# Kernel optimization log

Hardware: AMD Instinct MI355X
Metric: run time of the kernel (lower is better)

## Reference

```python
"""Hybrid diffusion / flow-matching backbone: 2 post-norm (DeepNorm) layers over latent tokens with an un-noised context prefix.

Inputs:
  x      (BATCH, SEQ, D_MODEL)     noisy latent tokens, flattened grid (row = t // GRID_W, col = t % GRID_W)
  c      (BATCH, D_MODEL)          per-sample conditioning (timestep + pooled condition)
  ctx    (BATCH, CTX_LEN, D_MODEL) context tokens (plain sequence, no position)
  c_ctx  (D_MODEL,)                learned constant conditioning vector for context tokens
  + stacked per-layer parameters.
Output: latent stream (BATCH, SEQ, D_MODEL).

Even layers: multi-head latent attention (A) and QK-normed grouped-query attention with 2-D axial rotary (B)
as parallel head groups sharing one combined input projection, a SiLU gate path, and one output projection.
Odd layers: FNet-style Fourier mixing (C) per channel group with a SiLU gate path and output projection.
Every layer: x <- LayerNorm(alpha * x + gate_adaLN * mixer(adaLN(x))).
"""
import jax, jax.numpy as jnp
from jax import lax
import numpy as np

D_MODEL = 2048
BATCH = 2
SEQ = 8192
DEPTH = 2

GRID_W = 64
CTX_LEN = 256
ROPE_THETA = 10000.0
Q_BLOCK = 128
LN_EPS = 1e-6
RMS_EPS = 1e-6

A_HEADS = 8
A_Q_LORA = 768
A_KV_LORA = 512
A_NOPE = 128
A_ROPE = 64
A_V = 128
A_SCALE = (A_NOPE + A_ROPE) ** -0.5
B_HEADS = 8
B_KV_HEADS = 2
B_GROUP = B_HEADS // B_KV_HEADS
B_HEAD_DIM = 128
B_SCALE = B_HEAD_DIM ** -0.5
A_WIDTH = A_HEADS * A_V
B_WIDTH = B_HEADS * B_HEAD_DIM
ATTN_WIDTH = A_WIDTH + B_WIDTH
ATTN_IN = A_Q_LORA + A_KV_LORA + A_ROPE + B_WIDTH + 2 * B_KV_HEADS * B_HEAD_DIM + ATTN_WIDTH
C_EXPAND = 2
C_WIDTH = C_EXPAND * D_MODEL
C_GROUPS = 16
C_GROUP_DIM = C_WIDTH // C_GROUPS

N_EVEN = (DEPTH + 1) // 2
N_ODD = DEPTH // 2
DEEPNORM_ALPHA = (2.0 * DEPTH) ** 0.25
DEEPNORM_BETA = (8.0 * DEPTH) ** -0.25


def layer_norm(x):
    xf = x.astype(jnp.float32)
    mu = jnp.mean(xf, axis=-1, keepdims=True)
    var = jnp.mean(jnp.square(xf - mu), axis=-1, keepdims=True)
    return ((xf - mu) * lax.rsqrt(var + LN_EPS)).astype(x.dtype)


def rms_norm(x, g):
    xf = x.astype(jnp.float32)
    y = xf * lax.rsqrt(jnp.mean(xf * xf, axis=-1, keepdims=True) + RMS_EPS)
    return (y * g.astype(jnp.float32)).astype(x.dtype)


def axial_rope_angles(rows, rot_dim):
    r, col = jnp.meshgrid(jnp.arange(rows), jnp.arange(GRID_W), indexing="ij")
    r = r.reshape(-1).astype(jnp.float32)
    col = col.reshape(-1).astype(jnp.float32)
    n_freq = rot_dim // 4
    inv = ROPE_THETA ** (-jnp.arange(n_freq, dtype=jnp.float32) / n_freq)
    return jnp.concatenate([r[:, None] * inv, col[:, None] * inv], axis=-1)


def apply_rope(x, ang):
    cos = jnp.cos(ang)[None, :, None, :]
    sin = jnp.sin(ang)[None, :, None, :]
    xf = x.astype(jnp.float32).reshape(*x.shape[:-1], -1, 2)
    x1, x2 = xf[..., 0], xf[..., 1]
    out = jnp.stack([x1 * cos - x2 * sin, x1 * sin + x2 * cos], axis=-1)
    return out.reshape(x.shape).astype(x.dtype)


def block_attention(q, k, v, scale):
    b, s, g, r, dk = q.shape
    nblk = s // Q_BLOCK
    qb = jnp.moveaxis(q.reshape(b, nblk, Q_BLOCK, g, r, dk), 1, 0)

    def one_block(qi):
        sc = jnp.einsum("bqgrd,bkgd->bgrqk", qi, k, preferred_element_type=jnp.float32) * scale
        p = jax.nn.softmax(sc, axis=-1).astype(v.dtype)
        return jnp.einsum("bgrqk,bkge->bqgre", p, v)

    out = lax.map(one_block, qb)
    return jnp.moveaxis(out, 0, 1).reshape(b, s, g, r, v.shape[-1])


def attn_project(h, w_in, wq_b, q_lora_g, kv_lora_g, wkv_b, qn_g, kn_g):
    b, l, _ = h.shape
    splits = np.cumsum([A_Q_LORA, A_KV_LORA, A_ROPE, B_WIDTH,
                        B_KV_HEADS * B_HEAD_DIM, B_KV_HEADS * B_HEAD_DIM]).tolist()
    z = h @ w_in
    c_q, c_kv, k_pe, q_b, k_b, v_b, gate = jnp.split(z, splits, axis=-1)
    q_a = (rms_norm(c_q, q_lora_g) @ wq_b).reshape(b, l, A_HEADS, A_NOPE + A_ROPE)
    kv_a = (rms_norm(c_kv, kv_lora_g) @ wkv_b).reshape(b, l, A_HEADS, A_NOPE + A_V)
    q_nope, q_pe = q_a[..., :A_NOPE], q_a[..., A_NOPE:]
    k_nope, v_a = kv_a[..., :A_NOPE], kv_a[..., A_NOPE:]
    k_pe = k_pe.reshape(b, l, 1, A_ROPE)
    q_b = rms_norm(q_b.reshape(b, l, B_HEADS, B_HEAD_DIM), qn_g)
    k_b = rms_norm(k_b.reshape(b, l, B_KV_HEADS, B_HEAD_DIM), kn_g)
    v_b = v_b.reshape(b, l, B_KV_HEADS, B_HEAD_DIM)
    return q_nope, q_pe, k_nope, k_pe, v_a, q_b, k_b, v_b, gate


def mla_qk(q_nope, q_pe, k_nope, k_pe):
    b, l, h, _ = q_nope.shape
    q = jnp.concatenate([q_nope, q_pe], axis=-1)[:, :, :, None, :]
    k = jnp.concatenate([k_nope, jnp.broadcast_to(k_pe, (b, l, h, A_ROPE))], axis=-1)
    return q, k


def gated_out(y_a, y_b, gate, w_out):
    b, l = y_a.shape[:2]
    y = jnp.concatenate([y_a.reshape(b, l, A_WIDTH), y_b.reshape(b, l, B_WIDTH)], axis=-1)
    return (y * jax.nn.silu(gate)) @ w_out


def attention_mixer(h_lat, h_ctx, ang_a, ang_b, w_in, wq_b, q_lora_g, kv_lora_g, wkv_b,
                    qn_g, kn_g, w_out, with_ctx_queries):
    b, s, _ = h_lat.shape
    lqn, lqp, lkn, lkp, lva, lqb, lkb, lvb, lgate = attn_project(
        h_lat, w_in, wq_b, q_lora_g, kv_lora_g, wkv_b, qn_g, kn_g)
    cqn, cqp, ckn, ckp, cva, cqb, ckb, cvb, cgate = attn_project(
        h_ctx, w_in, wq_b, q_lora_g, kv_lora_g, wkv_b, qn_g, kn_g)
    lqp, lkp = apply_rope(lqp, ang_a), apply_rope(lkp, ang_a)
    lqb, lkb = apply_rope(lqb, ang_b), apply_rope(lkb, ang_b)
    lq_a, lk_a = mla_qk(lqn, lqp, lkn, lkp)
    cq_a, ck_a = mla_qk(cqn, cqp, ckn, ckp)
    k_a_all = jnp.concatenate([ck_a, lk_a], axis=1)
    v_a_all = jnp.concatenate([cva, lva], axis=1)
    k_b_all = jnp.concatenate([ckb, lkb], axis=1)
    v_b_all = jnp.concatenate([cvb, lvb], axis=1)
    y_a = block_attention(lq_a, k_a_all, v_a_all, A_SCALE)
    y_b = block_attention(lqb.reshape(b, s, B_KV_HEADS, B_GROUP, B_HEAD_DIM), k_b_all, v_b_all, B_SCALE)
    out_lat = gated_out(y_a, y_b, lgate, w_out)
    out_ctx = None
    if with_ctx_queries:
        lc = h_ctx.shape[1]
        yc_a = block_attention(cq_a, ck_a, cva, A_SCALE)
        yc_b = block_attention(cqb.reshape(b, lc, B_KV_HEADS, B_GROUP, B_HEAD_DIM), ckb, cvb, B_SCALE)
        out_ctx = gated_out(yc_a, yc_b, cgate, w_out)
    return out_lat, out_ctx


def fourier_mixer(h, w_in, w_out):
    b, l, _ = h.shape
    u, gate = jnp.split(h @ w_in, 2, axis=-1)
    ug = u.reshape(b, l, C_GROUPS, C_GROUP_DIM).astype(jnp.float32)
    f = jnp.fft.fft2(ug, axes=(1, 3), norm="ortho").real.astype(h.dtype)
    y = f.reshape(b, l, C_WIDTH) * jax.nn.silu(gate)
    return y @ w_out


def modulation(cvec, ada_w, ada_b):
    m = jax.nn.silu(cvec) @ ada_w + ada_b
    return jnp.split(m, 3, axis=-1)


def modulate(x, shift, scale):
    return layer_norm(x) * (1.0 + scale) + shift


def post_norm(x, out, gate, g, bias):
    return layer_norm(DEEPNORM_ALPHA * x + gate * out) * g + bias


def setup_inputs(seed: int = 0) -> dict:
    key = jax.random.key(seed)
    ks = jax.random.split(key, 24)

    def nrm(k, shape, s):
        return jax.random.normal(k, shape, jnp.float32) * s

    def gain(k, shape):
        return 1.0 + 0.02 * jax.random.normal(k, shape, jnp.float32)

    return {
        "x": nrm(ks[0], (BATCH, SEQ, D_MODEL), 1.0),
        "c": nrm(ks[1], (BATCH, D_MODEL), 1.0),
        "ctx": nrm(ks[2], (BATCH, CTX_LEN, D_MODEL), 1.0),
        "c_ctx": nrm(ks[3], (D_MODEL,), 1.0),
        "ada_w": nrm(ks[4], (DEPTH, D_MODEL, 3 * D_MODEL), 0.5 * D_MODEL ** -0.5),
        "ada_b": nrm(ks[5], (DEPTH, 3 * D_MODEL), 0.01),
        "ln_g": gain(ks[6], (DEPTH, D_MODEL)),
        "ln_b": nrm(ks[7], (DEPTH, D_MODEL), 0.01),
        "w_in_attn": nrm(ks[8], (N_EVEN, D_MODEL, ATTN_IN), D_MODEL ** -0.5),
        "wq_b": nrm(ks[9], (N_EVEN, A_Q_LORA, A_HEADS * (A_NOPE + A_ROPE)), A_Q_LORA ** -0.5),
        "q_lora_norm": gain(ks[10], (N_EVEN, A_Q_LORA)),
        "kv_lora_norm": gain(ks[11], (N_EVEN, A_KV_LORA)),
        "wkv_b": nrm(ks[12], (N_EVEN, A_KV_LORA, A_HEADS * (A_NOPE + A_V)), A_KV_LORA ** -0.5),
        "q_norm_b": gain(ks[13], (N_EVEN, B_HEAD_DIM)),
        "k_norm_b": gain(ks[14], (N_EVEN, B_HEAD_DIM)),
        "w_out_attn": nrm(ks[15], (N_EVEN, ATTN_WIDTH, D_MODEL), DEEPNORM_BETA * ATTN_WIDTH ** -0.5),
        "w_in_fourier": nrm(ks[16], (N_ODD, D_MODEL, 2 * C_WIDTH), D_MODEL ** -0.5),
        "w_out_fourier": nrm(ks[17], (N_ODD, C_WIDTH, D_MODEL), DEEPNORM_BETA * C_WIDTH ** -0.5),
    }


def reference(x, c, ctx, c_ctx, ada_w, ada_b, ln_g, ln_b, w_in_attn, wq_b, q_lora_norm,
              kv_lora_norm, wkv_b, q_norm_b, k_norm_b, w_out_attn, w_in_fourier, w_out_fourier):
    rows = x.shape[1] // GRID_W
    ang_a = axial_rope_angles(rows, A_ROPE)
    ang_b = axial_rope_angles(rows, B_HEAD_DIM)
    xc = ctx
    for i in range(DEPTH):
        j = i // 2
        ctx_needed = i < DEPTH - 1
        sh_l, sc_l, g_l = [m[:, None, :] for m in modulation(c, ada_w[i], ada_b[i])]
        h_lat = modulate(x, sh_l, sc_l)
        o_ctx = None
        g_c = None
        if i % 2 == 0:
            sh_c, sc_c, g_c = modulation(c_ctx, ada_w[i], ada_b[i])
            h_ctx = modulate(xc, sh_c, sc_c)
            o_lat, o_ctx = attention_mixer(
                h_lat, h_ctx, ang_a, ang_b, w_in_attn[j], wq_b[j], q_lora_norm[j],
                kv_lora_norm[j], wkv_b[j], q_norm_b[j], k_norm_b[j], w_out_attn[j], ctx_needed)
        else:
            o_lat = fourier_mixer(h_lat, w_in_fourier[j], w_out_fourier[j])
            if ctx_needed:
                sh_c, sc_c, g_c = modulation(c_ctx, ada_w[i], ada_b[i])
                o_ctx = fourier_mixer(modulate(xc, sh_c, sc_c), w_in_fourier[j], w_out_fourier[j])
        x = post_norm(x, o_lat, g_l, ln_g[i], ln_b[i])
        if ctx_needed:
            xc = post_norm(xc, o_ctx, g_c, ln_g[i], ln_b[i])
    return x
```

## Files before the change

kernel.hip:

```cpp
#include <hip/hip_runtime.h>
#include <hip/hip_cooperative_groups.h>
#include <cstdio>
#include <cstdint>
namespace cg = cooperative_groups;

#ifndef MK_MULTI
#define MK_MULTI 0
#endif
#ifndef PHMASK
#define PHMASK 0xffff
#endif
#define PH_ON(n) ((PHMASK >> (n)) & 1)

typedef unsigned short bf16_t;
typedef short bf16x8 __attribute__((ext_vector_type(8)));
typedef short s16x4 __attribute__((ext_vector_type(4)));
typedef float f32x4 __attribute__((ext_vector_type(4)));
typedef float f32x16 __attribute__((ext_vector_type(16)));
typedef unsigned u32x4 __attribute__((ext_vector_type(4)));
typedef unsigned u32x2 __attribute__((ext_vector_type(2)));
#define LAS __attribute__((address_space(3)))

constexpr int DM = 2048, NB = 2, SEQ = 8192, CTX = 256, NLAT = NB * SEQ, NTOK = NLAT + NB * CTX, LKV = SEQ + CTX;
constexpr int ZW = 3072;
constexpr int NWI = 5120;
constexpr float ALPHA = 1.4142135623730951f;
constexpr int NPH = 14;
constexpr int LDS_BYTES = 131072;

constexpr size_t al256(size_t x) { return (x + 255) / 256 * 256; }
constexpr size_t OFF_WI = 0;
constexpr size_t OFF_WQ = OFF_WI + (size_t)NWI * 2048 * 2;
constexpr size_t OFF_WKV = OFF_WQ + (size_t)1536 * 768 * 2;
constexpr size_t OFF_WO = OFF_WKV + (size_t)2048 * 512 * 2;
constexpr size_t OFF_WFU = OFF_WO + (size_t)2048 * 2048 * 2;
constexpr size_t OFF_WFG = OFF_WFU + (size_t)4096 * 2048 * 2;
constexpr size_t OFF_WOF = OFF_WFG + (size_t)4096 * 2048 * 2;
constexpr size_t OFF_WUB = OFF_WOF + (size_t)2048 * 4096 * 2;
constexpr size_t OFF_TT = OFF_WUB + (size_t)2048 * 4096 * 2;
constexpr size_t OFF_TRIG = OFF_TT + (size_t)256 * 256 * 2;
constexpr size_t OFF_MOD = OFF_TRIG + (size_t)1024 * 2048 * 2;
constexpr size_t OFF_L = al256(OFF_MOD + (size_t)2 * 3 * 6144 * 4);
constexpr size_t OFF_H = OFF_L;
constexpr size_t OFF_CQN = OFF_H;
constexpr size_t OFF_CKVN = OFF_CQN + (size_t)NLAT * 768 * 2;
constexpr size_t OFF_Z = OFF_H + (size_t)NTOK * 2048 * 2;
constexpr size_t OFF_SG0 = OFF_Z + (size_t)NTOK * ZW * 2;
constexpr size_t OFF_QB = OFF_SG0 + (size_t)NLAT * 2048 * 2;
constexpr size_t OFF_KB = OFF_QB + (size_t)NLAT * 1024 * 2;
constexpr size_t OFF_VB = OFF_KB + (size_t)NB * 2 * LKV * 128 * 2;
constexpr size_t OFF_KPE = OFF_VB + (size_t)NB * 2 * LKV * 128 * 2;
constexpr size_t OFF_QA = OFF_KPE + (size_t)NB * LKV * 64 * 2;
constexpr size_t OFF_KA = OFF_QA + (size_t)NLAT * 1536 * 2;
constexpr size_t OFF_VA = OFF_KA + (size_t)NB * 8 * LKV * 128 * 2;
constexpr size_t END0 = OFF_VA + (size_t)NB * 8 * LKV * 128 * 2;
constexpr int NZS = 33024;
constexpr size_t OFF_ZS = OFF_L;
constexpr size_t OFF_H1 = OFF_ZS;
constexpr size_t OFF_PT = OFF_ZS + (size_t)NZS * 2048 * 2;
constexpr size_t OFF_XR = OFF_PT;
constexpr size_t OFF_XR128 = OFF_XR + (size_t)NLAT * 2048 * 2;
constexpr size_t OFF_SG = OFF_PT + (size_t)4096 * NLAT * 2;
constexpr size_t END1 = OFF_SG + (size_t)NLAT * 4096 * 2;
constexpr size_t WS_NEED = END0 > END1 ? END0 : END1;

struct Params {
    const float *x, *c, *ctx, *c_ctx, *ada_w, *ada_b, *ln_g, *ln_b, *w_in_attn, *wq_b, *q_lora_g, *kv_lora_g, *wkv_b, *qn_g, *kn_g, *w_out_attn, *w_in_f, *w_out_f;
    float* out; unsigned char* ws; int ph_lo, ph_hi;
};

__device__ __forceinline__ unsigned cvtpk(float lo, float hi) { unsigned r; asm("v_cvt_pk_bf16_f32 %0, %1, %2" : "=v"(r) : "v"(lo), "v"(hi)); return r; }
__device__ __forceinline__ int tid_l() { int t = threadIdx.x; asm volatile("" : "+v"(t)); return t; }
__device__ __forceinline__ int bid_l() { int t = blockIdx.x; asm volatile("" : "+s"(t)); return t; }
__device__ __forceinline__ float bflo(unsigned w) { return __uint_as_float(w << 16); }
__device__ __forceinline__ float bfhi(unsigned w) { return __uint_as_float(w & 0xffff0000u); }
__device__ __forceinline__ float bf2f(bf16_t b) { return __uint_as_float(((unsigned)b) << 16); }
__device__ __forceinline__ bf16_t f2bf(float f) { return (bf16_t)(cvtpk(f, 0.f) & 0xffffu); }
__device__ __forceinline__ float wave_sum(float v) {
#pragma unroll
    for (int o = 32; o > 0; o >>= 1) v += __shfl_xor(v, o);
    return v;
}
__device__ __forceinline__ float sum16(float v) {
#pragma unroll
    for (int o = 8; o > 0; o >>= 1) v += __shfl_xor(v, o);
    return v;
}
__device__ __forceinline__ float silu(float x) { return x / (1.f + __expf(-x)); }
__device__ __forceinline__ void unpack8(u32x4 w, float (&v)[8]) {
    v[0] = bflo(w.x); v[1] = bfhi(w.x); v[2] = bflo(w.y); v[3] = bfhi(w.y); v[4] = bflo(w.z); v[5] = bfhi(w.z); v[6] = bflo(w.w); v[7] = bfhi(w.w);
}
__device__ __forceinline__ u32x4 pack8(const float (&v)[8]) { u32x4 w; w.x = cvtpk(v[0], v[1]); w.y = cvtpk(v[2], v[3]); w.z = cvtpk(v[4], v[5]); w.w = cvtpk(v[6], v[7]); return w; }
__device__ __forceinline__ float cos_rev(float r) { return __builtin_amdgcn_cosf(r); }
__device__ __forceinline__ float sin_rev(float r) { return __builtin_amdgcn_sinf(r); }
__device__ __forceinline__ void rope8(float (&v)[8], int i0, int nhalf, float prow, float pcol) {
// ... 218 lines not shown
    for (int r = 0; r < 16; ++r) ps += p0[r];
#pragma unroll
    for (int r = 0; r < 16; ++r) ps += p1[r];
    { auto rr = __builtin_amdgcn_permlane32_swap(__float_as_uint(ps), __float_as_uint(ps), false, false);
      ps = __uint_as_float(rr[0]) + __uint_as_float(rr[1]); }
    l_reg = l_reg * alpha + ps;
#define PK4(P, BASE, OUT) do { unsigned a0 = cvtpk_v(P[BASE + 0], P[BASE + 1]), a1 = cvtpk_v(P[BASE + 2], P[BASE + 3]);   \
    unsigned b0 = cvtpk_v(P[BASE + 4], P[BASE + 5]), b1 = cvtpk_v(P[BASE + 6], P[BASE + 7]);                              \
    auto r0 = __builtin_amdgcn_permlane32_swap(a0, b0, false, false); auto r1 = __builtin_amdgcn_permlane32_swap(a1, b1, false, false); \
    u32x4 w = {r0[0], r1[0], r0[1], r1[1]}; OUT = *reinterpret_cast<bf16x8*>(&w); } while (0)
    PK4(p0, 0, pa0); PK4(p0, 8, pa1); PK4(p1, 0, pa2); PK4(p1, 8, pa3);
#undef PK4
}
template <int XD>
__device__ __forceinline__ void qkt(f32x16& p0, f32x16& p1, const char* Ks, const char* Xs, const bf16x8* qr, const bf16x8* qx, int r32, int hi) {
    p0 = f32x16{}; p1 = f32x16{};
#pragma unroll
    for (int d0 = 0; d0 < 8; ++d0) { const int cb = (d0 * 16 + hi * 8) * 2;
        bf16x8 b0 = *reinterpret_cast<const bf16x8*>(Ks + KSWZ(r32, cb));
        bf16x8 b1 = *reinterpret_cast<const bf16x8*>(Ks + KSWZ(32 + r32, cb));
        p0 = __builtin_amdgcn_mfma_f32_32x32x16_bf16(b0, qr[d0], p0, 0, 0, 0);
        p1 = __builtin_amdgcn_mfma_f32_32x32x16_bf16(b1, qr[d0], p1, 0, 0, 0); }
    if constexpr (XD > 0) {
#pragma unroll
        for (int d0 = 0; d0 < XD / 16; ++d0) { const int cb = (d0 * 16 + hi * 8) * 2;
            bf16x8 b0 = *reinterpret_cast<const bf16x8*>(Xs + XSWZ(r32, cb));
            bf16x8 b1 = *reinterpret_cast<const bf16x8*>(Xs + XSWZ(32 + r32, cb));
            p0 = __builtin_amdgcn_mfma_f32_32x32x16_bf16(b0, qx[d0], p0, 0, 0, 0);
            p1 = __builtin_amdgcn_mfma_f32_32x32x16_bf16(b1, qx[d0], p1, 0, 0, 0); }
    }
}
__device__ __forceinline__ int v_st(int k, int c) { const int kk = (k & ~0xC) | ((k & 4) << 1) | ((k & 8) >> 1); return ((kk >> 3) * 4 + (c >> 5)) * 512 + ((kk & 7) * 32 + (c & 31)) * 2; }
__device__ __forceinline__ int v_rd_base(int lane) { return ((lane & 3) << 3) | (((lane >> 2) & 3) << 6) | (((lane >> 4) & 1) << 5) | (((lane >> 5) & 1) << 8); }
constexpr int v_rd_off(int d0, int ks, int half) { return d0 * 512 + ks * 4096 + half * 2048; }
template <int OFF> __device__ __forceinline__ s16x4 tr_read(int vb) {
    s16x4 r; asm volatile("ds_read_b64_tr_b16 %0, %1 offset:%2" : "=&v"(r) : "v"(vb), "i"(OFF) : "memory"); return r;
}
template <int D0> __device__ __forceinline__ void pv_one(f32x16& od, int vb, bf16x8 pa0, bf16x8 pa1, bf16x8 pa2, bf16x8 pa3) {
    const s16x4 l0 = tr_read<v_rd_off(D0, 0, 0)>(vb), h0 = tr_read<v_rd_off(D0, 0, 1)>(vb), l1 = tr_read<v_rd_off(D0, 1, 0)>(vb), h1 = tr_read<v_rd_off(D0, 1, 1)>(vb);
    const s16x4 l2 = tr_read<v_rd_off(D0, 2, 0)>(vb), h2 = tr_read<v_rd_off(D0, 2, 1)>(vb), l3 = tr_read<v_rd_off(D0, 3, 0)>(vb), h3 = tr_read<v_rd_off(D0, 3, 1)>(vb);
    asm volatile("s_waitcnt lgkmcnt(0)" ::: "memory"); SBAR();
#define PK(L, H) (bf16x8){L[0], L[1], L[2], L[3], H[0], H[1], H[2], H[3]}
    od = __builtin_amdgcn_mfma_f32_32x32x16_bf16(pa0, PK(l0, h0), od, 0, 0, 0);
    od = __builtin_amdgcn_mfma_f32_32x32x16_bf16(pa1, PK(l1, h1), od, 0, 0, 0);
    od = __builtin_amdgcn_mfma_f32_32x32x16_bf16(pa2, PK(l2, h2), od, 0, 0, 0);
    od = __builtin_amdgcn_mfma_f32_32x32x16_bf16(pa3, PK(l3, h3), od, 0, 0, 0);
#undef PK
}
__device__ __forceinline__ void pv_d0(f32x16* o, int vb, bf16x8 pa0, bf16x8 pa1, bf16x8 pa2, bf16x8 pa3) {
    pv_one<0>(o[0], vb, pa0, pa1, pa2, pa3); pv_one<1>(o[1], vb, pa0, pa1, pa2, pa3); pv_one<2>(o[2], vb, pa0, pa1, pa2, pa3); pv_one<3>(o[3], vb, pa0, pa1, pa2, pa3);
}
template <int XD, int SDEPTH, int LDQ>
__device__ __forceinline__ void attn_body(const bf16_t* __restrict__ Qb, const bf16_t* __restrict__ Kh, const bf16_t* __restrict__ Vh, const bf16_t* __restrict__ Kx,
                                          bf16_t* __restrict__ Yb, int seq, char* lds, const float SCALE) {
    const int tid = tid_l(), wid = tid >> 6, lane = tid & 63, r32 = lane & 31, hi = lane >> 5;
    char* V_lds = lds; char* K_lds = lds + 2 * A_SHM_V; char* X_lds = lds + 2 * A_SHM_V + 2 * A_SHM_K;
    float* wsf = (float*)(lds + 2 * A_SHM_V + 2 * A_SHM_K + 2 * A_SHM_X) + wid * 64; float* li_l = wsf; float* al_l = wsf + 32;
    float m_reg = -1e30f, l_reg = 0; f32x16 o[4] = {}; bf16x8 qr[8]; bf16x8 qx[XD > 0 ? XD / 16 : 1];
    const bf16_t* Qw = Qb + (long)(wid * 32 + r32) * LDQ + hi * 8;
#pragma unroll
    for (int d0 = 0; d0 < 8; ++d0) qr[d0] = *reinterpret_cast<const bf16x8*>(Qw + d0 * 16);
    if constexpr (XD > 0) {
#pragma unroll
        for (int d0 = 0; d0 < XD / 16; ++d0) qx[d0] = *reinterpret_cast<const bf16x8*>(Qw + 128 + d0 * 16);
    }
    const int sr = tid >> 4, sc = (tid & 15) * 8, vst0 = v_st(sr, sc), vst1 = v_st(32 + sr, sc);
    const int xr = tid >> 3, xc = (tid & 7) * 8;
    const int vb0 = (int)(uintptr_t)V_lds + v_rd_base(lane);
    struct { bf16x8 vs0, vs1, ks0, ks1, xs; } sr_[SDEPTH];
#define SLOAD(i, k0) do { sr_[i].vs0 = *(const bf16x8*)(&Vh[(long)((k0) + sr) * 128 + sc]); sr_[i].vs1 = *(const bf16x8*)(&Vh[(long)((k0) + 32 + sr) * 128 + sc]); \
    sr_[i].ks0 = *(const bf16x8*)(&Kh[(long)((k0) + sr) * 128 + sc]); sr_[i].ks1 = *(const bf16x8*)(&Kh[(long)((k0) + 32 + sr) * 128 + sc]); \
    if constexpr (XD > 0) sr_[i].xs = *(const bf16x8*)(&Kx[(long)((k0) + xr) * 64 + xc]); } while (0)
#define SWRITE(b, i) do { *(bf16x8*)(V_lds + (b) * A_SHM_V + vst0) = sr_[i].vs0;          \
    *(bf16x8*)(V_lds + (b) * A_SHM_V + vst1) = sr_[i].vs1; int kc = sc * 2;               \
    *(bf16x8*)(K_lds + (b) * A_SHM_K + KSWZ(sr, kc)) = sr_[i].ks0;                       \
    *(bf16x8*)(K_lds + (b) * A_SHM_K + KSWZ(32 + sr, kc)) = sr_[i].ks1;                  \
    if constexpr (XD > 0) *(bf16x8*)(X_lds + (b) * A_SHM_X + XSWZ(xr, xc * 2)) = sr_[i].xs; } while (0)
#define SWAIT() do { if constexpr (SDEPTH == 2) { if constexpr (XD > 0) asm volatile("s_waitcnt vmcnt(5)" ::: "memory"); else asm volatile("s_waitcnt vmcnt(4)" ::: "memory"); } \
    else asm volatile("s_waitcnt vmcnt(0)" ::: "memory"); } while (0)
#define RESC(a) do { if (__any((a) < 1.f)) { if (hi == 0) al_l[r32] = (a); asm volatile("s_waitcnt lgkmcnt(0)" ::: "memory"); \
    _Pragma("unroll") for (int d = 0; d < 4; ++d) _Pragma("unroll") for (int r = 0; r < 16; ++r) o[d][r] *= al_l[crow(r, hi)]; } } while (0)
    f32x16 pA0, pA1, pB0, pB1; float mnA, mnB, alA, alB; bf16x8 pa0, pa1, pa2, pa3; const int NT = seq / 64;
    constexpr int SE = 0, SO = SDEPTH - 1;
    SLOAD(SE, 0); asm volatile("s_waitcnt vmcnt(0)" ::: "memory"); SWRITE(0, SE); __syncthreads();
    qkt<XD>(pA0, pA1, K_lds, X_lds, qr, qx, r32, hi); partialSM(pA0, pA1, m_reg, mnA, alA, SCALE);
    SLOAD(SO, 64); if constexpr (SDEPTH == 2) { if (2 < NT) SLOAD(SE, 2 * 64); }
    SWAIT(); SWRITE(1, SO); __syncthreads();
    for (int j = 1; j + 1 < NT; j += 2) {
        SBAR(); qkt<XD>(pB0, pB1, K_lds + A_SHM_K, X_lds + A_SHM_X, qr, qx, r32, hi);
        finishSM(pA0, pA1, alA, l_reg, pa0, pa1, pa2, pa3); SBAR();
        SLOAD(SO, (j + SDEPTH) * 64); SBAR();
        pv_d0(o, vb0, pa0, pa1, pa2, pa3); partialSM(pB0, pB1, m_reg, mnB, alB, SCALE);
        __syncthreads(); SWAIT(); SWRITE(0, SE);
        RESC(alB); __syncthreads();
        SBAR(); qkt<XD>(pA0, pA1, K_lds, X_lds, qr, qx, r32, hi);
        finishSM(pB0, pB1, alB, l_reg, pa0, pa1, pa2, pa3); SBAR();
        if (SDEPTH == 1 || j + 3 < NT) SLOAD(SE, (j + 1 + SDEPTH) * 64); SBAR();
        pv_d0(o, vb0 + A_SHM_V, pa0, pa1, pa2, pa3); partialSM(pA0, pA1, m_reg, mnA, alA, SCALE);
        __syncthreads(); SWAIT(); SWRITE(1, SO);
        RESC(alA); __syncthreads();
    }
    SBAR(); qkt<XD>(pB0, pB1, K_lds + A_SHM_K, X_lds + A_SHM_X, qr, qx, r32, hi);
    finishSM(pA0, pA1, alA, l_reg, pa0, pa1, pa2, pa3); SBAR();
    pv_d0(o, vb0, pa0, pa1, pa2, pa3); partialSM(pB0, pB1, m_reg, mnB, alB, SCALE);
    __syncthreads(); RESC(alB);
    finishSM(pB0, pB1, alB, l_reg, pa0, pa1, pa2, pa3); SBAR();
    pv_d0(o, vb0 + A_SHM_V, pa0, pa1, pa2, pa3);
    if (hi == 0) li_l[r32] = l_reg; asm volatile("s_waitcnt lgkmcnt(0)" ::: "memory");
    float rli[16];
#pragma unroll
    for (int r = 0; r < 16; ++r) rli[r] = __builtin_amdgcn_rcpf(li_l[crow(r, hi)]);
    bf16_t* Yw = Yb + (long)(wid * 32) * 2048;
#pragma unroll
    for (int r = 0; r < 16; ++r) { const int orow = crow(r, hi);
#pragma unroll
        for (int d0 = 0; d0 < 4; ++d0) { bf16_t* yp = Yw + (long)orow * 2048 + d0 * 32 + r32; *yp = f2bf(o[d0][r] * rli[r] * bf2f(*yp)); } }
    __syncthreads();
#undef SLOAD
#undef SWRITE
#undef SWAIT
#undef RESC
}

__device__ __forceinline__ void tconv_tile(const float* src, int ld, int k0, int sc0, bf16_t* dst, int ldd, int n0, float* tile) {
    const int tid = tid_l();
#pragma unroll
    for (int i = 0; i < 2; ++i) { const int r = (tid >> 4) + 32 * i, c = (tid & 15) * 4;
        f32x4 v = {0.f, 0.f, 0.f, 0.f}; if (sc0 >= 0) v = *(const f32x4*)(src + (size_t)(k0 + r) * ld + sc0 + c);
        tile[r * 65 + c] = v[0]; tile[r * 65 + c + 1] = v[1]; tile[r * 65 + c + 2] = v[2]; tile[r * 65 + c + 3] = v[3]; }
    __syncthreads();
    { const int n = tid >> 3, k8 = (tid & 7) * 8; float v[8];
#pragma unroll
      for (int j = 0; j < 8; ++j) v[j] = tile[(k8 + j) * 65 + n];
      *(u32x4*)(dst + (size_t)(n0 + n) * ldd + k0 + k8) = pack8(v); }
    __syncthreads();
}
__device__ __forceinline__ int wi_src(int n0) {
    if (n0 < 1280) return n0;
    if (n0 < 2304) return 1344 + (n0 - 1280);
    if (n0 < 2560) return 2368 + (n0 - 2304);
    if (n0 < 2816) return 2624 + (n0 - 2560);
    if (n0 < 2880) return 1280 + (n0 - 2816);
    if (n0 < 3072) return -1;
    return 2880 + (n0 - 3072);
}

__device__ __forceinline__ void phase_prep(const Params& p, float* ldsf) {
    const int tid = tid_l(), G = gridDim.x, bid = blockIdx.x, lane = tid & 63, wid = tid >> 6;
    unsigned char* ws = p.ws;
    float* sv = ldsf; float* red = ldsf + 3 * 2048;
    for (int i = tid; i < 3 * 2048; i += 512) { const int vec = i >> 11, k = i & 2047; const float v = vec < 2 ? p.c[vec * 2048 + k] : p.c_ctx[k]; sv[i] = silu(v); }
    __syncthreads();
    float* mod = (float*)(ws + OFF_MOD);
    for (int unit = bid; unit < 384; unit += G) {
        const int layer = unit / 192, col0 = (unit % 192) * 32, kc = tid >> 3, c4 = (tid & 7) * 4;
        const float* W = p.ada_w + (size_t)layer * 2048 * 6144 + col0 + c4;
        f32x4 a0 = {0, 0, 0, 0}, a1 = a0, a2 = a0;
#pragma unroll 4
        for (int i = 0; i < 32; ++i) { const int k = kc + 64 * i; const f32x4 w = *(const f32x4*)(W + (size_t)k * 6144);
            a0 += w * sv[k]; a1 += w * sv[2048 + k]; a2 += w * sv[4096 + k]; }
#pragma unroll
        for (int j = 0; j < 4; ++j) {
#pragma unroll
            for (int o = 8; o < 64; o <<= 1) { a0[j] += __shfl_xor(a0[j], o); a1[j] += __shfl_xor(a1[j], o); a2[j] += __shfl_xor(a2[j], o); } }
        if (lane < 8) {
#pragma unroll
            for (int j = 0; j < 4; ++j) { red[(wid * 3 + 0) * 32 + c4 + j] = a0[j]; red[(wid * 3 + 1) * 32 + c4 + j] = a1[j]; red[(wid * 3 + 2) * 32 + c4 + j] = a2[j]; } }
        __syncthreads();
        if (tid < 96) { const int vec = tid >> 5, cc = tid & 31; float s = 0;
#pragma unroll
            for (int w = 0; w < 8; ++w) s += red[(w * 3 + vec) * 32 + cc];
            mod[(layer * 3 + vec) * 6144 + col0 + cc] = s + p.ada_b[layer * 6144 + col0 + cc]; }
        __syncthreads();
    }
    __syncthreads();
    float* tile = ldsf;
    for (int T = bid; T < 8224; T += G) {
        int t = T;
        if (t < 2560) { const int kt = t & 31, nt = t >> 5; tconv_tile(p.w_in_attn, 4928, kt * 64, wi_src(nt * 64), (bf16_t*)(ws + OFF_WI), 2048, nt * 64, tile); continue; }
        t -= 2560;
        if (t < 288) { const int kt = t % 12, nt = t / 12; tconv_tile(p.wq_b, 1536, kt * 64, nt * 64, (bf16_t*)(ws + OFF_WQ), 768, nt * 64, tile); continue; }
        t -= 288;
        if (t < 256) { const int kt = t & 7, nt = t >> 3; tconv_tile(p.wkv_b, 2048, kt * 64, nt * 64, (bf16_t*)(ws + OFF_WKV), 512, nt * 64, tile); continue; }
        t -= 256;
        if (t < 1024) { const int kt = t & 31, nt = t >> 5; tconv_tile(p.w_out_attn, 2048, kt * 64, nt * 64, (bf16_t*)(ws + OFF_WO), 2048, nt * 64, tile); continue; }
        t -= 1024;
        if (t < 2048) { const int kt = t & 31, nt = t >> 5; tconv_tile(p.w_in_f, 8192, kt * 64, 4096 + nt * 64, (bf16_t*)(ws + OFF_WFG), 2048, nt * 64, tile); continue; }
        t -= 2048;
        { const int kt = t & 63, nt = t >> 6; tconv_tile(p.w_out_f, 2048, kt * 64, nt * 64, (bf16_t*)(ws + OFF_WOF), 4096, nt * 64, tile); }
    }
    { bf16_t* Wub = (bf16_t*)(ws + OFF_WUB);
      for (int i = bid * 512 + tid; i < 2048 * 512; i += G * 512) { const int k = i >> 9, c8 = (i & 511) * 8;
          const f32x4 a = *(const f32x4*)(p.w_in_f + (size_t)k * 8192 + c8), b = *(const f32x4*)(p.w_in_f + (size_t)k * 8192 + c8 + 4);
          float v[8] = {a[0], a[1], a[2], a[3], b[0], b[1], b[2], b[3]}; *(u32x4*)(Wub + (size_t)k * 4096 + c8) = pack8(v); } }
    { bf16_t* Tt = (bf16_t*)(ws + OFF_TT);
      for (int i = bid * 512 + tid; i < 65536; i += G * 512) { const int j = i >> 8, n2 = i & 255; const int jj = j <= 128 ? j : j - 128;
          const float rev = (float)((jj * n2) & 255) * (1.f / 256.f); const float v = (j <= 128 ? cos_rev(rev) : sin_rev(rev)) * 0.0625f; Tt[i] = f2bf(v); } }
    { bf16_t* Tr = (bf16_t*)(ws + OFF_TRIG);
      for (int i = bid * 512 + tid; i < 1024 * 2048; i += G * 512) { const int m = i >> 11, n = i & 2047, np = n & 1023;
          const float rev = (float)((m * np) & 1023) * (1.f / 1024.f); Tr[i] = f2bf(n < 1024 ? cos_rev(rev) : sin_rev(rev)); } }
}

// ... 143 lines not shown
    const bf16_t* PT = (const bf16_t*)(p.ws + OFF_PT); bf16_t* ZS = (bf16_t*)(p.ws + OFF_ZS);
    for (int u = blockIdx.x; u < 4128; u += G) {
        int bg, k2; if (u < 4096) { bg = u >> 7; k2 = u & 127; } else { bg = u - 4096; k2 = 128; }
        const int b = bg >> 4, g = bg & 15;
        const bf16_t* Pp = PT + (size_t)(g * 256 + k2) * NLAT + b * SEQ + 2 * tid;
        const bool hasQ = (k2 >= 1 && k2 <= 127);
        const bf16_t* Qp = PT + (size_t)(g * 256 + 128 + k2) * NLAT + b * SEQ + 2 * tid;
        float zr[8][2], zi[8][2];
#pragma unroll
        for (int q = 0; q < 8; ++q) { const unsigned w = *(const unsigned*)(Pp + 1024 * q); zr[q][0] = bflo(w); zr[q][1] = bfhi(w);
            if (hasQ) { const unsigned w2 = *(const unsigned*)(Qp + 1024 * q); zi[q][0] = -bflo(w2); zi[q][1] = -bfhi(w2); } else { zi[q][0] = 0.f; zi[q][1] = 0.f; } }
        constexpr float R = 0.70710678118654752f;
        constexpr float CK[8] = {1.f, R, 0.f, -R, -1.f, -R, 0.f, R}, SK[8] = {0.f, R, 1.f, R, 0.f, -R, -1.f, -R};
#pragma unroll
        for (int s = 0; s < 8; ++s) {
            float yr[2] = {0.f, 0.f}, yi[2] = {0.f, 0.f};
#pragma unroll
            for (int q = 0; q < 8; ++q) { const float ck = CK[(s * q) & 7], sk = SK[(s * q) & 7];
#pragma unroll
                for (int e = 0; e < 2; ++e) { yr[e] += zr[q][e] * ck + zi[q][e] * sk; yi[e] += zi[q][e] * ck - zr[q][e] * sk; } }
            float a[2], bq[2];
#pragma unroll
            for (int e = 0; e < 2; ++e) { const float rev = (float)(s * (2 * tid + e)) * (1.f / 8192.f); const float cs = cos_rev(rev), sn = sin_rev(rev);
                a[e] = yr[e] * cs + yi[e] * sn; bq[e] = yi[e] * cs - yr[e] * sn; }
            const size_t rho = (u < 4096) ? (size_t)((bg * 8 + s) * 128 + k2) : (size_t)(32768 + bg * 8 + s);
            *(unsigned*)(ZS + rho * 2048 + 2 * tid) = cvtpk(a[0], a[1]);
            *(unsigned*)(ZS + rho * 2048 + 1024 + 2 * tid) = cvtpk(bq[0], bq[1]);
        }
    }
}

__device__ __forceinline__ void phase_combine(const Params& p) {
    const int tid = tid_l(), lane = tid & 63, wid = tid >> 6, G = gridDim.x;
    const bf16_t* XR = (const bf16_t*)(p.ws + OFF_XR); const bf16_t* XR128 = (const bf16_t*)(p.ws + OFF_XR128); bf16_t* SG = (bf16_t*)(p.ws + OFF_SG);
    constexpr float NRM = 0.011048543456039806f;
    for (int r = blockIdx.x * 8 + wid; r < NLAT; r += G * 8) {
        const int b = r >> 13, k1 = r & (SEQ - 1), rm = b * SEQ + ((SEQ - k1) & (SEQ - 1));
        const bf16_t* x0 = XR + (size_t)r * 2048; const bf16_t* xm = XR + (size_t)rm * 2048; bf16_t* sg = SG + (size_t)r * 4096;
#pragma unroll
        for (int it = 0; it < 8; ++it) {
            const int c0 = (it * 64 + lane) * 8, g = c0 >> 8, k20 = c0 & 255;
            float f[8], gt[8]; unpack8(*(const u32x4*)(sg + c0), gt);
            if (k20 < 128) unpack8(*(const u32x4*)(x0 + g * 128 + k20), f);
            else {
#pragma unroll
                for (int j = 0; j < 8; ++j) { const int k2 = k20 + j; f[j] = (k2 == 128) ? bf2f(XR128[(size_t)r * 16 + g]) : bf2f(xm[g * 128 + 256 - k2]); } }
#pragma unroll
            for (int j = 0; j < 8; ++j) f[j] = f[j] * NRM * gt[j];
            *(u32x4*)(sg + c0) = pack8(f);
        }
    }
}

__global__ __launch_bounds__(512) void mega(Params p) {
    extern __shared__ __attribute__((aligned(16))) unsigned char shm[];
    cg::grid_group grid = cg::this_grid();
    LAS unsigned char* lds = (LAS unsigned char*)shm;
    unsigned char* ws = p.ws;
    const int G = gridDim.x, bid = blockIdx.x;
    const float* mod = (const float*)(ws + OFF_MOD);
    for (int ph = p.ph_lo; ph < p.ph_hi; ++ph) {
        if (PH_ON(0) && ph == 0) phase_prep(p, (float*)shm);
        else if (PH_ON(1) && ph == 1) { phase_ln0(p); phase_fold(p, lds); }
        else if (PH_ON(2) && ph == 2) {
            pg8::Gemm gm{(const bf16_t*)(ws + OFF_H), (const bf16_t*)(ws + OFF_WI), NTOK, NWI, 2048, 2048, 2048};
            pg8::StaticOrder S; S.init(gm.M, gm.N, G, bid);
            pg8::EpiB<FZ> E{FZ{(bf16_t*)(ws + OFF_Z), (bf16_t*)(ws + OFF_SG0)}};
            pg8::gemm_phase(lds, gm, S, E);
        }
        else if (PH_ON(3) && ph == 3) phase_postz(p);
        else if (PH_ON(4) && ph == 4) {
            { pg8::Gemm gm{(const bf16_t*)(ws + OFF_CQN), (const bf16_t*)(ws + OFF_WQ), NLAT, 1536, 768, 768, 768};
              pg8::StaticOrder S; S.init(gm.M, gm.N, G, bid);
              pg8::EpiB<FQa> E{FQa{(bf16_t*)(ws + OFF_QA)}};
              pg8::gemm_phase(lds, gm, S, E); }
            { pg8::Gemm gm{(const bf16_t*)(ws + OFF_CKVN), (const bf16_t*)(ws + OFF_WKV), NTOK, 2048, 512, 512, 512};
              pg8::StaticOrder S; S.init(gm.M, gm.N, G, bid);
              pg8::EpiB<FKva> E{FKva{(bf16_t*)(ws + OFF_KA), (bf16_t*)(ws + OFF_VA)}};
              pg8::gemm_phase(lds, gm, S, E); }
        }
        else if (PH_ON(5) && ph == 5) {
            bf16_t* Y = (bf16_t*)(ws + OFF_SG0);
            for (int u = bid; u < 256; u += G) {
                const int head = u & 7, qblk = u >> 3;
                for (int b = 0; b < NB; ++b) {
                    const size_t t0 = (size_t)b * SEQ + qblk * 256;
                    attn_body<64, 1, 1536>((const bf16_t*)(ws + OFF_QA) + t0 * 1536 + head * 192,
                                           (const bf16_t*)(ws + OFF_KA) + (size_t)(b * 8 + head) * LKV * 128, (const bf16_t*)(ws + OFF_VA) + (size_t)(b * 8 + head) * LKV * 128,
                                           (const bf16_t*)(ws + OFF_KPE) + (size_t)b * LKV * 64, Y + t0 * 2048 + head * 128, LKV, (char*)shm, 0.07216878364870322f);
                }
                for (int b = 0; b < NB; ++b) {
                    const size_t t0 = (size_t)b * SEQ + qblk * 256; const int kvh = head >> 2;
                    attn_body<0, 2, 1024>((const bf16_t*)(ws + OFF_QB) + t0 * 1024 + head * 128,
                                          (const bf16_t*)(ws + OFF_KB) + (size_t)(b * 2 + kvh) * LKV * 128, (const bf16_t*)(ws + OFF_VB) + (size_t)(b * 2 + kvh) * LKV * 128,
                                          nullptr, Y + t0 * 2048 + 1024 + head * 128, LKV, (char*)shm, 0.08838834764831845f);
                }
            }
        }
        else if (PH_ON(6) && ph == 6) {
            pg8::Gemm gm{(const bf16_t*)(ws + OFF_SG0), (const bf16_t*)(ws + OFF_WO), NLAT, 2048, 2048, 2048, 2048};
            pg8::StaticOrder S; S.init(gm.M, gm.N, G, bid);
            pg8::EpiF<FRes> E{FRes{p.x, mod + 4096, p.out}};
            pg8::gemm_phase(lds, gm, S, E);
        }
        else if (PH_ON(7) && ph == 7) phase_ln1(p);
        else if (PH_ON(8) && ph == 8) {
            { pg8::Gemm gm{(const bf16_t*)(ws + OFF_WFU), (const bf16_t*)(ws + OFF_H1), 4096, NLAT, 2048, 2048, 2048};
              pg8::StaticOrder S; S.init(gm.M, gm.N, G, bid);
              pg8::EpiB<FStore> E{FStore{(bf16_t*)(ws + OFF_PT), NLAT}};
              pg8::gemm_phase(lds, gm, S, E); }
            { pg8::Gemm gm{(const bf16_t*)(ws + OFF_H1), (const bf16_t*)(ws + OFF_WFG), NLAT, 4096, 2048, 2048, 2048};
              pg8::StaticOrder S; S.init(gm.M, gm.N, G, bid);
              pg8::EpiB<FSilu> E{FSilu{(bf16_t*)(ws + OFF_SG), 4096}};
              pg8::gemm_phase(lds, gm, S, E); }
        }
        else if (PH_ON(9) && ph == 9) phase_radix8(p);
        else if (PH_ON(10) && ph == 10) {
            pg8::Gemm gm{(const bf16_t*)(ws + OFF_TRIG), (const bf16_t*)(ws + OFF_ZS), 1024, NZS, 2048, 2048, 2048};
            pg8::StaticOrder S; S.init(gm.M, gm.N, G, bid);
            pg8::EpiB<FXr> E{FXr{(bf16_t*)(ws + OFF_XR), (bf16_t*)(ws + OFF_XR128)}};
            pg8::gemm_phase(lds, gm, S, E);
        }
        else if (PH_ON(11) && ph == 11) phase_combine(p);
        else if (PH_ON(12) && ph == 12) {
            pg8::Gemm gm{(const bf16_t*)(ws + OFF_SG), (const bf16_t*)(ws + OFF_WOF), NLAT, 2048, 4096, 4096, 4096};
            pg8::StaticOrder S; S.init(gm.M, gm.N, G, bid);
            pg8::EpiF<FRes> E{FRes{p.out, mod + 3 * 6144 + 4096, p.out}};
            pg8::gemm_phase(lds, gm, S, E);
        }
        else if (PH_ON(13) && ph == 13) phase_ln2(p);
        if (ph + 1 < p.ph_hi) grid.sync();
    }
}

extern "C" void kernel_launch(void* const* d_in, const int* in_sizes, int n_in, void* d_out, int out_size, void* d_ws, size_t ws_size, hipStream_t stream) {
    static int grid = 0;
    if (grid == 0) {
        if (n_in != 18 || in_sizes[0] != NLAT * DM || out_size != NLAT * DM || ws_size < WS_NEED) {
            fprintf(stderr, "kernel_launch: shape/workspace mismatch (n_in %d, in0 %d, out %d, ws %zu, need %zu)\n", n_in, n_in > 0 ? in_sizes[0] : -1, out_size, ws_size, (size_t)WS_NEED); grid = -1; return; }
        int dev = 0, cus = 0, per_cu = 0;
        hipGetDevice(&dev); hipDeviceGetAttribute(&cus, hipDeviceAttributeMultiprocessorCount, dev);
        if (hipFuncSetAttribute((const void*)mega, hipFuncAttributeMaxDynamicSharedMemorySize, LDS_BYTES) != hipSuccess) { fprintf(stderr, "kernel_launch: hipFuncSetAttribute failed\n"); grid = -1; return; }
        if (hipOccupancyMaxActiveBlocksPerMultiprocessor(&per_cu, (const void*)mega, 512, LDS_BYTES) != hipSuccess || per_cu < 1) { fprintf(stderr, "kernel_launch: occupancy query says %d\n", per_cu); per_cu = 1; }
        (void)hipGetLastError();
        grid = cus * 1;
        if (grid > 256) grid = 256;
    }
    if (grid < 0) return;
    Params p{};
    p.x = (const float*)d_in[0]; p.c = (const float*)d_in[1]; p.ctx = (const float*)d_in[2]; p.c_ctx = (const float*)d_in[3]; p.ada_w = (const float*)d_in[4]; p.ada_b = (const float*)d_in[5];
    p.ln_g = (const float*)d_in[6]; p.ln_b = (const float*)d_in[7]; p.w_in_attn = (const float*)d_in[8]; p.wq_b = (const float*)d_in[9]; p.q_lora_g = (const float*)d_in[10];
    p.kv_lora_g = (const float*)d_in[11]; p.wkv_b = (const float*)d_in[12]; p.qn_g = (const float*)d_in[13]; p.kn_g = (const float*)d_in[14]; p.w_out_attn = (const float*)d_in[15];
    p.w_in_f = (const float*)d_in[16]; p.w_out_f = (const float*)d_in[17]; p.out = (float*)d_out; p.ws = (unsigned char*)d_ws;
#if MK_MULTI
    for (int ph = 0; ph < NPH; ++ph) { p.ph_lo = ph; p.ph_hi = ph + 1; hipLaunchKernelGGL(mega, dim3(grid), dim3(512), LDS_BYTES, stream, p); }
#else
    p.ph_lo = 0; p.ph_hi = NPH;
    void* args[] = {&p};
    hipError_t e = hipLaunchCooperativeKernel((const void*)mega, dim3(grid), dim3(512), args, LDS_BYTES, stream);
    if (e != hipSuccess) fprintf(stderr, "kernel_launch: cooperative launch failed: %s (grid %d)\n", hipGetErrorString(e), grid);
#endif
}
```

Baseline: 3.734 ms.

## Replace cooperative grid.sync with hierarchical per-XCD atomic barrier

Adds a two-level software grid barrier. Blocks first synchronise through per-XCD counters in workspace, and one representative per XCD then meets at a top-level counter; this replaces cg grid.sync between the mega-kernel phases after phase 0. The aim is to cut cross-die atomic traffic and barrier latency at each of the 13 phase boundaries. In exchange it adds a spin-with-timeout path, extra LDS state and workspace words, and it relies on all blocks being co-resident and on XCC_ID detection being correct. It also adds a REP_PH/dry-run facility for repeating a phase, which is disabled by default.

```diff
diff --git a/kernel.hip b/kernel.hip
--- a/kernel.hip
+++ b/kernel.hip
@@ -11,6 +11,9 @@
 #define PHMASK 0xffff
 #endif
 #define PH_ON(n) ((PHMASK >> (n)) & 1)
+#ifndef REP_PH
+#define REP_PH -1
+#endif
 
 typedef unsigned short bf16_t;
 typedef short bf16x8 __attribute__((ext_vector_type(8)));
@@ -26,7 +29,8 @@
 constexpr int NWI = 5120;
 constexpr float ALPHA = 1.4142135623730951f;
 constexpr int NPH = 14;
-constexpr int LDS_BYTES = 131072;
+constexpr int LDS_STAGE = 131072;
+constexpr int LDS_BYTES = LDS_STAGE + 256;
 
 constexpr size_t al256(size_t x) { return (x + 255) / 256 * 256; }
 constexpr size_t OFF_WI = 0;
@@ -40,7 +44,8 @@
 constexpr size_t OFF_TT = OFF_WUB + (size_t)2048 * 4096 * 2;
 constexpr size_t OFF_TRIG = OFF_TT + (size_t)256 * 256 * 2;
 constexpr size_t OFF_MOD = OFF_TRIG + (size_t)1024 * 2048 * 2;
-constexpr size_t OFF_L = al256(OFF_MOD + (size_t)2 * 3 * 6144 * 4);
+constexpr size_t OFF_BAR = al256(OFF_MOD + (size_t)2 * 3 * 6144 * 4);
+constexpr size_t OFF_L = al256(OFF_BAR + (size_t)3456 * 4);
 constexpr size_t OFF_H = OFF_L;
 constexpr size_t OFF_CQN = OFF_H;
 constexpr size_t OFF_CKVN = OFF_CQN + (size_t)NLAT * 768 * 2;
@@ -365,7 +370,7 @@
 }
 template <int XD, int SDEPTH, int LDQ>
 __device__ __forceinline__ void attn_body(const bf16_t* __restrict__ Qb, const bf16_t* __restrict__ Kh, const bf16_t* __restrict__ Vh, const bf16_t* __restrict__ Kx,
-                                          bf16_t* __restrict__ Yb, int seq, char* lds, const float SCALE) {
+                                          bf16_t* __restrict__ Yb, int seq, char* lds, const float SCALE, const bool dry) {
     const int tid = tid_l(), wid = tid >> 6, lane = tid & 63, r32 = lane & 31, hi = lane >> 5;
     char* V_lds = lds; char* K_lds = lds + 2 * A_SHM_V; char* X_lds = lds + 2 * A_SHM_V + 2 * A_SHM_K;
     float* wsf = (float*)(lds + 2 * A_SHM_V + 2 * A_SHM_K + 2 * A_SHM_X) + wid * 64; float* li_l = wsf; float* al_l = wsf + 32;
@@ -424,6 +429,7 @@
 #pragma unroll
     for (int r = 0; r < 16; ++r) rli[r] = __builtin_amdgcn_rcpf(li_l[crow(r, hi)]);
     bf16_t* Yw = Yb + (long)(wid * 32) * 2048;
+    if (!dry)
 #pragma unroll
     for (int r = 0; r < 16; ++r) { const int orow = crow(r, hi);
 #pragma unroll
@@ -461,6 +467,7 @@
 __device__ __forceinline__ void phase_prep(const Params& p, float* ldsf) {
     const int tid = tid_l(), G = gridDim.x, bid = blockIdx.x, lane = tid & 63, wid = tid >> 6;
     unsigned char* ws = p.ws;
+    if (bid == 0) { unsigned* bw = (unsigned*)(ws + OFF_BAR); for (int i = tid; i < 3456; i += 512) bw[i] = 0u; }
     float* sv = ldsf; float* red = ldsf + 3 * 2048;
     for (int i = tid; i < 3 * 2048; i += 512) { const int vec = i >> 11, k = i & 2047; const float v = vec < 2 ? p.c[vec * 2048 + k] : p.c_ctx[k]; sv[i] = silu(v); }
     __syncthreads();
@@ -710,6 +717,67 @@
     }
 }
 
+#define XB_TMO      128
+#define XB_XCNT(j)  (256  + 64 * (j))
+#define XB_XSUB(j)  (1280 + 64 * (j))
+#define XB_XGEN(j)  (2304 + 64 * (j))
+#define XB_TOP      3328
+#define XB_TOPGEN   3392
+#define XCD_BAR_WORDS 3456
+#define XB_SPIN_CAP (1u << 20)
+__device__ __forceinline__ unsigned xb_ld(unsigned* p)              { return __hip_atomic_load(p, __ATOMIC_RELAXED, __HIP_MEMORY_SCOPE_AGENT); }
+__device__ __forceinline__ unsigned xb_add(unsigned* p, unsigned v) { return __hip_atomic_fetch_add(p, v, __ATOMIC_RELAXED, __HIP_MEMORY_SCOPE_AGENT); }
+__device__ __forceinline__ unsigned xb_xcc_id() { return (unsigned)__builtin_amdgcn_s_getreg((3 << 11) | 20) & 0xFu; }
+#define XB_SPIN(cond, bar) do { unsigned _sp = 0; while (cond) { __builtin_amdgcn_s_sleep(1); \
+    if ((++_sp & 255u) == 0u) { if (xb_ld(&(bar)[XB_TMO])) break; if (_sp > XB_SPIN_CAP) { atomicAdd(&(bar)[XB_TMO], 1u); break; } } } } while (0)
+struct XcdBarrier { unsigned* bar; unsigned x; volatile LAS unsigned* st; };
+__device__ __forceinline__ XcdBarrier xcd_barrier_post(unsigned* bar, volatile LAS unsigned* st) {
+    XcdBarrier b; b.bar = bar; b.x = xb_xcc_id(); b.st = st;
+    if (threadIdx.x == 0) (void)xb_add(&bar[XB_XCNT(b.x)], 1u);
+    return b;
+}
+__device__ __forceinline__ void xcd_barrier_complete(unsigned* bar, unsigned x, unsigned& nloc, unsigned& nx) {
+    const unsigned G = gridDim.x * gridDim.y * gridDim.z;
+    unsigned sum, cnt, mine, sp = 0u;
+    for (;;) {
+        sum = 0u; cnt = 0u; mine = 0u;
+#pragma unroll
+        for (unsigned j = 0; j < 16; ++j) { const unsigned c = xb_ld(&bar[XB_XCNT(j)]); sum += c; cnt += (c > 0u) ? 1u : 0u; mine = (j == x) ? c : mine; }
+        if (sum == G) break;
+        __builtin_amdgcn_s_sleep(1);
+        if ((++sp & 255u) == 0u) { if (xb_ld(&bar[XB_TMO])) break; if (sp > XB_SPIN_CAP) { atomicAdd(&bar[XB_TMO], 1u); break; } }
+    }
+    nloc = mine > 0u ? mine : 1u; nx = cnt > 0u ? cnt : 1u;
+}
+__device__ __forceinline__ void xcd_barrier(const XcdBarrier& b) {
+    asm volatile("s_waitcnt vmcnt(0)" ::: "memory");
+    __syncthreads();
+    if (threadIdx.x == 0) {
+        unsigned* bar = b.bar;
+        __builtin_amdgcn_s_waitcnt(0);
+        unsigned nloc = b.st[0], nx = b.st[1];
+        if (nloc == 0u) { xcd_barrier_complete(bar, b.x, nloc, nx); b.st[0] = nloc; b.st[1] = nx; }
+        const unsigned old = xb_add(&bar[XB_XSUB(b.x)], 1u);
+        const unsigned gen = old / nloc;
+        if (old + 1u == (gen + 1u) * nloc) {
+            __builtin_amdgcn_fence(__ATOMIC_RELEASE, "agent");
+            asm volatile("s_waitcnt vmcnt(0)" ::: "memory");
+            const unsigned og = xb_add(&bar[XB_TOP], 1u);
+            const unsigned tg = og / nx;
+            if (og + 1u == (tg + 1u) * nx) xb_add(&bar[XB_TOPGEN], 1u);
+            else XB_SPIN(xb_ld(&bar[XB_TOPGEN]) == tg, bar);
+            __builtin_amdgcn_fence(__ATOMIC_ACQUIRE, "agent");
+            xb_add(&bar[XB_XGEN(b.x)], 1u);
+            asm volatile("s_waitcnt vmcnt(0)" ::: "memory");
+        } else {
+            XB_SPIN(xb_ld(&bar[XB_XGEN(b.x)]) == gen, bar);
+            __builtin_amdgcn_fence(__ATOMIC_ACQUIRE, "agent");
+            asm volatile("s_waitcnt vmcnt(0)" ::: "memory");
+        }
+    }
+    __syncthreads();
+}
+
 __global__ __launch_bounds__(512) void mega(Params p) {
     extern __shared__ __attribute__((aligned(16))) unsigned char shm[];
     cg::grid_group grid = cg::this_grid();
@@ -717,7 +785,15 @@
     unsigned char* ws = p.ws;
     const int G = gridDim.x, bid = blockIdx.x;
     const float* mod = (const float*)(ws + OFF_MOD);
+    volatile LAS unsigned* bst = (volatile LAS unsigned*)(lds + LDS_STAGE);
+    if (threadIdx.x < 2) bst[threadIdx.x] = 0u;
+    __syncthreads();
+    XcdBarrier xb; xb.bar = (unsigned*)(ws + OFF_BAR); xb.x = 0; xb.st = bst;
     for (int ph = p.ph_lo; ph < p.ph_hi; ++ph) {
+      const int reps = (ph == REP_PH) ? 2 : 1;
+      for (int rep = 0; rep < reps; ++rep) {
+        const bool dry = rep + 1 < reps; (void)dry;
+        if (rep) grid.sync();
         if (PH_ON(0) && ph == 0) phase_prep(p, (float*)shm);
         else if (PH_ON(1) && ph == 1) { phase_ln0(p); phase_fold(p, lds); }
         else if (PH_ON(2) && ph == 2) {
@@ -745,13 +821,13 @@
                     const size_t t0 = (size_t)b * SEQ + qblk * 256;
                     attn_body<64, 1, 1536>((const bf16_t*)(ws + OFF_QA) + t0 * 1536 + head * 192,
                                            (const bf16_t*)(ws + OFF_KA) + (size_t)(b * 8 + head) * LKV * 128, (const bf16_t*)(ws + OFF_VA) + (size_t)(b * 8 + head) * LKV * 128,
-                                           (const bf16_t*)(ws + OFF_KPE) + (size_t)b * LKV * 64, Y + t0 * 2048 + head * 128, LKV, (char*)shm, 0.07216878364870322f);
+                                           (const bf16_t*)(ws + OFF_KPE) + (size_t)b * LKV * 64, Y + t0 * 2048 + head * 128, LKV, (char*)shm, 0.07216878364870322f, dry);
                 }
                 for (int b = 0; b < NB; ++b) {
                     const size_t t0 = (size_t)b * SEQ + qblk * 256; const int kvh = head >> 2;
                     attn_body<0, 2, 1024>((const bf16_t*)(ws + OFF_QB) + t0 * 1024 + head * 128,
                                           (const bf16_t*)(ws + OFF_KB) + (size_t)(b * 2 + kvh) * LKV * 128, (const bf16_t*)(ws + OFF_VB) + (size_t)(b * 2 + kvh) * LKV * 128,
-                                          nullptr, Y + t0 * 2048 + 1024 + head * 128, LKV, (char*)shm, 0.08838834764831845f);
+                                          nullptr, Y + t0 * 2048 + 1024 + head * 128, LKV, (char*)shm, 0.08838834764831845f, dry);
                 }
             }
         }
@@ -787,7 +863,10 @@
             pg8::gemm_phase(lds, gm, S, E);
         }
         else if (PH_ON(13) && ph == 13) phase_ln2(p);
-        if (ph + 1 < p.ph_hi) grid.sync();
+      }
+        if (ph + 1 < p.ph_hi) {
+            if (ph == 0) { grid.sync(); xb = xcd_barrier_post((unsigned*)(ws + OFF_BAR), bst); }
+            else xcd_barrier(xb); }
     }
 }
 
@@ -797,7 +876,7 @@
         if (n_in != 18 || in_sizes[0] != NLAT * DM || out_size != NLAT * DM || ws_size < WS_NEED) {
             fprintf(stderr, "kernel_launch: shape/workspace mismatch (n_in %d, in0 %d, out %d, ws %zu, need %zu)\n", n_in, n_in > 0 ? in_sizes[0] : -1, out_size, ws_size, (size_t)WS_NEED); grid = -1; return; }
         int dev = 0, cus = 0, per_cu = 0;
-        hipGetDevice(&dev); hipDeviceGetAttribute(&cus, hipDeviceAttributeMultiprocessorCount, dev);
+        (void)hipGetDevice(&dev); (void)hipDeviceGetAttribute(&cus, hipDeviceAttributeMultiprocessorCount, dev);
         if (hipFuncSetAttribute((const void*)mega, hipFuncAttributeMaxDynamicSharedMemorySize, LDS_BYTES) != hipSuccess) { fprintf(stderr, "kernel_launch: hipFuncSetAttribute failed\n"); grid = -1; return; }
         if (hipOccupancyMaxActiveBlocksPerMultiprocessor(&per_cu, (const void*)mega, 512, LDS_BYTES) != hipSuccess || per_cu < 1) { fprintf(stderr, "kernel_launch: occupancy query says %d\n", per_cu); per_cu = 1; }
         (void)hipGetLastError();
```

Measured after the change: 3.502 ms. 6.2% less time.
